# Performance work log

Hardware: AMD Instinct MI355X
Metric: run time of the kernel (lower is better)

Reference implementation:

```python
import jax, jax.numpy as jnp
from jax import lax

D_MODEL = 2048
BATCH = 4
SEQ = 2048
DEPTH = 1
DEC_BATCH = 8
DEC_SEQ = 8
PAST_LEN = 16384
PAGE_SIZE = 128

D_MIX = D_MODEL
D_A = D_MIX // 2
D_B = D_MIX - D_A
HEAD_DIM_A = 128
N_HEADS_A = D_A // HEAD_DIM_A
HEAD_DIM_B = 128
N_HEADS_B = D_B // HEAD_DIM_B
D_IN = 4 * D_A + 3 * D_B
SPLITS = [D_A, 2 * D_A, 3 * D_A, 4 * D_A, 4 * D_A + D_B, 4 * D_A + 2 * D_B]
D_FF = 5632
GLA_CHUNK = 32
Q_BLOCK = 128
N_MOD = 9
SB_BIAS_INIT = -9.0
EPS = 1e-6


def rmsnorm(x, g):
    xf = x.astype(jnp.float32)
    y = xf * lax.rsqrt(jnp.mean(xf * xf, axis=-1, keepdims=True) + EPS)
    return (y * g.astype(jnp.float32)).astype(x.dtype)


def head_rmsnorm(o, g):
    of = o.astype(jnp.float32)
    y = of * lax.rsqrt(jnp.mean(of * of, axis=-1, keepdims=True) + EPS)
    return y.reshape(o.shape[0], o.shape[1], -1) * g.astype(jnp.float32)


def modulate(h, shift, scale):
    return h * (1.0 + scale[:, None, :]) + shift[:, None, :]


def swiglu(h, w_gate, w_up, w_down):
    return (jax.nn.silu(h @ w_gate) * (h @ w_up)) @ w_down


def forget_lower_bounds(lb_logits):
    logits = jnp.concatenate([lb_logits.astype(jnp.float32), jnp.zeros((1, lb_logits.shape[1]), jnp.float32)], axis=0)
    return jnp.cumsum(jax.nn.softmax(logits, axis=0), axis=0)[:lb_logits.shape[0]]


def gated_linear_recurrence(q, k, v, logf, s0, chunk):
    B, T, H, DK = q.shape
    DV = v.shape[-1]
    n = T // chunk

    def to_chunks(a):
        return a.reshape(B, n, chunk, H, a.shape[-1]).transpose(1, 0, 2, 3, 4)

    causal = jnp.tril(jnp.ones((chunk, chunk), dtype=bool))

    def step(s, xs):
        qi, ki, vi, fi = xs
        b = jnp.cumsum(fi, axis=1)
        b_last = b[:, -1:]
        q_dec = qi * jnp.exp(b)
        k_inv = ki * jnp.exp(-b)
        k_end = ki * jnp.exp(b_last - b)
        a = jnp.einsum('bthk,bshk->bhts', q_dec, k_inv)
        a = jnp.where(causal, a, 0.0)
        o = jnp.einsum('bhts,bshv->bthv', a, vi) + jnp.einsum('bthk,bhkv->bthv', q_dec, s)
        s = jnp.exp(b_last[:, 0])[..., None] * s + jnp.einsum('bshk,bshv->bhkv', k_end, vi)
        return s, o

    s_fin, o = lax.scan(step, s0, (to_chunks(q), to_chunks(k), to_chunks(v), to_chunks(logf)))
    return o.transpose(1, 0, 2, 3, 4).reshape(B, T, H, DV), s_fin


def stick_breaking_block(q, k_segs, v_segs, q_pos, k_pos, bias):
    qf = q.astype(jnp.float32) * (HEAD_DIM_B ** -0.5)
    z = jnp.concatenate([jnp.einsum('bqhd,bkhd->bhqk', qf, kk.astype(jnp.float32)) for kk in k_segs], axis=-1)
    z = z + bias.astype(jnp.float32)[None, :, None, None]
    visible = k_pos[None, :] < q_pos[:, None]
    log1mb = jnp.where(visible, jax.nn.log_sigmoid(-z), 0.0)
    rev = lax.cumsum(log1mb, axis=3, reverse=True)
    a = jnp.exp(jnp.where(visible, z + rev, -jnp.inf))
    out = 0.0
    off = 0
    for vv in v_segs:
        L = vv.shape[1]
        out = out + jnp.einsum('bhqk,bkhd->bqhd', a[..., off:off + L], vv.astype(jnp.float32))
        off += L
    return out


def stick_breaking(q, k, v, k_past, v_past, bias):
    Tq = q.shape[1]
    past = 0 if k_past is None else k_past.shape[1]
    pos = jnp.arange(past + Tq, dtype=jnp.int32)
    outs = []
    for start in range(0, Tq, Q_BLOCK):
        end = min(start + Q_BLOCK, Tq)
        k_segs = ([] if k_past is None else [k_past]) + [k[:, :end]]
        v_segs = ([] if v_past is None else [v_past]) + [v[:, :end]]
        outs.append(stick_breaking_block(q[:, start:end], k_segs, v_segs,
                                         pos[past + start:past + end], pos[:past + end], bias))
    return jnp.concatenate(outs, axis=1)


def token_mixer(h, lb, s0, k_past, v_past, chunk, w_in, g_out_a, g_out_b, b_sb, w_out):
    B, T, _ = h.shape
    proj = h @ w_in
    q_a, f_a, i_a, g_a, q_b, k_b, v_b = jnp.split(proj, SPLITS, axis=-1)

    def heads_a(t):
        return t.reshape(B, T, N_HEADS_A, HEAD_DIM_A)

    def heads_b(t):
        return t.reshape(B, T, N_HEADS_B, HEAD_DIM_B)

    f = lb + (1.0 - lb) * jax.nn.sigmoid(f_a.astype(jnp.float32))
    o_a, s_fin = gated_linear_recurrence(
        heads_a(q_a.astype(jnp.float32)) * (HEAD_DIM_A ** -0.5),
        heads_a(1.0 - f), heads_a(i_a.astype(jnp.float32)), heads_a(jnp.log(f)),
        s0.astype(jnp.float32), chunk)
    o_a = head_rmsnorm(o_a, g_out_a).astype(h.dtype) * jax.nn.silu(g_a)

    kh, vh = heads_b(k_b), heads_b(v_b)
    o_b = head_rmsnorm(stick_breaking(heads_b(q_b), kh, vh, k_past, v_past, b_sb), g_out_b).astype(h.dtype)

    out = jnp.concatenate([o_a, o_b], axis=-1) @ w_out
    return out, s_fin.astype(s0.dtype), kh, vh


def decoder_layer(x, c, lb, s0, k_past, v_past, chunk,
                  norm_ffn1, norm_mix, norm_ffn2, w_mod, b_mod,
                  w_ffn1_gate, w_ffn1_up, w_ffn1_down,
                  w_in, g_out_a, g_out_b, b_sb, w_out,
                  w_ffn2_gate, w_ffn2_up, w_ffn2_down):
    mod = jax.nn.silu(c) @ w_mod + b_mod
    sh1, sc1, ga1, sh2, sc2, ga2, sh3, sc3, ga3 = jnp.split(mod, N_MOD, axis=-1)
    h = modulate(rmsnorm(x, norm_ffn1), sh1, sc1)
    x = x + 0.5 * ga1[:, None, :] * swiglu(h, w_ffn1_gate, w_ffn1_up, w_ffn1_down)
    h = modulate(rmsnorm(x, norm_mix), sh2, sc2)
    m, s_fin, k_new, v_new = token_mixer(h, lb, s0, k_past, v_past, chunk, w_in, g_out_a, g_out_b, b_sb, w_out)
    x = x + ga2[:, None, :] * m
    h = modulate(rmsnorm(x, norm_ffn2), sh3, sc3)
    x = x + 0.5 * ga3[:, None, :] * swiglu(h, w_ffn2_gate, w_ffn2_up, w_ffn2_down)
    return x, s_fin, k_new, v_new


def final_norm(x, c, norm_final, w_final_mod, b_final_mod):
    shift, scale = jnp.split(jax.nn.silu(c) @ w_final_mod + b_final_mod, 2, axis=-1)
    return modulate(rmsnorm(x, norm_final), shift, scale)


def setup_inputs(seed: int = 0) -> dict:
    key = jax.random.key(seed)
    it = iter(jax.random.split(key, 40))

    def nrm(shape, std):
        return std * jax.random.normal(next(it), shape, dtype=jnp.float32)

    n_pages = PAST_LEN // PAGE_SIZE
    n_used = DEC_BATCH * n_pages
    n_phys = n_used + max(1, n_used // 4)
    page_table = jax.random.permutation(next(it), n_phys)[:n_used].reshape(DEC_BATCH, n_pages).astype(jnp.int32)
    sd = D_MODEL ** -0.5
    return {
        "x_prompt": nrm((BATCH, SEQ, D_MODEL), 1.0),
        "x_sample": nrm((DEC_BATCH, DEC_SEQ, D_MODEL), 1.0),
        "cache_k": nrm((DEPTH, n_phys, PAGE_SIZE, N_HEADS_B, HEAD_DIM_B), 1.0),
        "cache_v": nrm((DEPTH, n_phys, PAGE_SIZE, N_HEADS_B, HEAD_DIM_B), 1.0),
        "state_hgrn": nrm((DEPTH, DEC_BATCH, N_HEADS_A, HEAD_DIM_A, HEAD_DIM_A), 0.4),
        "page_table": page_table,
        "c_prompt": nrm((BATCH, D_MODEL), 1.0),
        "c_sample": nrm((DEC_BATCH, D_MODEL), 1.0),
        "lb_logits": nrm((DEPTH, D_A), 0.1),
        "norm_ffn1": 1.0 + nrm((DEPTH, D_MODEL), 0.02),
        "norm_mix": 1.0 + nrm((DEPTH, D_MODEL), 0.02),
        "norm_ffn2": 1.0 + nrm((DEPTH, D_MODEL), 0.02),
        "w_mod": nrm((DEPTH, D_MODEL, N_MOD * D_MODEL), 0.5 * sd),
        "b_mod": nrm((DEPTH, N_MOD * D_MODEL), 0.02),
        "w_ffn1_gate": nrm((DEPTH, D_MODEL, D_FF), sd),
        "w_ffn1_up": nrm((DEPTH, D_MODEL, D_FF), sd),
        "w_ffn1_down": nrm((DEPTH, D_FF, D_MODEL), D_FF ** -0.5),
        "w_in": nrm((DEPTH, D_MODEL, D_IN), sd),
        "g_out_a": 1.0 + nrm((DEPTH, D_A), 0.02),
        "g_out_b": 1.0 + nrm((DEPTH, D_B), 0.02),
        "b_sb": SB_BIAS_INIT + nrm((DEPTH, N_HEADS_B), 0.1),
        "w_out": nrm((DEPTH, D_MIX, D_MODEL), D_MIX ** -0.5),
        "w_ffn2_gate": nrm((DEPTH, D_MODEL, D_FF), sd),
        "w_ffn2_up": nrm((DEPTH, D_MODEL, D_FF), sd),
        "w_ffn2_down": nrm((DEPTH, D_FF, D_MODEL), D_FF ** -0.5),
        "norm_final": 1.0 + nrm((D_MODEL,), 0.02),
        "w_final_mod": nrm((D_MODEL, 2 * D_MODEL), 0.5 * sd),
        "b_final_mod": nrm((2 * D_MODEL,), 0.02),
    }


def reference(x_prompt, x_sample, cache_k, cache_v, state_hgrn, page_table, c_prompt, c_sample,
              lb_logits, norm_ffn1, norm_mix, norm_ffn2, w_mod, b_mod,
              w_ffn1_gate, w_ffn1_up, w_ffn1_down, w_in, g_out_a, g_out_b, b_sb, w_out,
              w_ffn2_gate, w_ffn2_up, w_ffn2_down, norm_final, w_final_mod, b_final_mod):
    lbs = forget_lower_bounds(lb_logits)
    xp, xs = x_prompt, x_sample
    n_dec = x_sample.shape[0]
    s0_prompt = jnp.zeros((x_prompt.shape[0], N_HEADS_A, HEAD_DIM_A, HEAD_DIM_A), x_prompt.dtype)
    chunk_prompt = min(GLA_CHUNK, x_prompt.shape[1])
    chunk_sample = x_sample.shape[1]
    kp_l, vp_l, sp_l, ks_l, vs_l, ss_l = [], [], [], [], [], []
    for l in range(DEPTH):
        lw = (norm_ffn1[l], norm_mix[l], norm_ffn2[l], w_mod[l], b_mod[l],
              w_ffn1_gate[l], w_ffn1_up[l], w_ffn1_down[l],
              w_in[l], g_out_a[l], g_out_b[l], b_sb[l], w_out[l],
              w_ffn2_gate[l], w_ffn2_up[l], w_ffn2_down[l])
        xp, sp, kp, vp = decoder_layer(xp, c_prompt, lbs[l], s0_prompt, None, None, chunk_prompt, *lw)
        k_past = jnp.take(cache_k[l], page_table, axis=0).reshape(n_dec, -1, N_HEADS_B, HEAD_DIM_B)
        v_past = jnp.take(cache_v[l], page_table, axis=0).reshape(n_dec, -1, N_HEADS_B, HEAD_DIM_B)
        xs, ss, ks, vs = decoder_layer(xs, c_sample, lbs[l], state_hgrn[l], k_past, v_past, chunk_sample, *lw)
        kp_l.append(kp); vp_l.append(vp); sp_l.append(sp)
        ks_l.append(ks); vs_l.append(vs); ss_l.append(ss)
    y_prompt = final_norm(xp, c_prompt, norm_final, w_final_mod, b_final_mod)
    y_sample = final_norm(xs, c_sample, norm_final, w_final_mod, b_final_mod)
    k_prompt = jnp.stack(kp_l)
    v_prompt = jnp.stack(vp_l)
    k_sample = jnp.stack(ks_l)
    v_sample = jnp.stack(vs_l)
    s_prompt = jnp.stack(sp_l)
    s_sample = jnp.stack(ss_l)
    return (y_prompt, y_sample, k_prompt, v_prompt, k_sample, v_sample, s_prompt, s_sample)
```

## Files before the change

### kernel.hip

```cpp
#include <hip/hip_runtime.h>
#include <cstdio>
#include <cstdint>

constexpr int DM = 2048, SEQ = 2048, NB = 4, MP = NB * SEQ  , DECB = 8, DECT = 8, MS = DECB * DECT  ;
constexpr int MREAL = MP + MS  , MPAD = 8448  ;
constexpr int DFF = 5632, DIN = 7168, NMODC = 9 * DM  , NFMODC = 2 * DM;
constexpr int DA = 1024, NHEAD = 8, HD = 128, PAST = 16384, PAGE = 128, NPAGES = PAST / PAGE  ;
constexpr float EPS = 1e-6f, QSCALE = 0.08838834764831845f  ;
constexpr float LOG2E = 1.4426950408889634f, LN2 = 0.6931471805599453f;
constexpr size_t OFF_YP = 0, OFF_YS = OFF_YP + (size_t)MP * DM, OFF_KP = OFF_YS + (size_t)MS * DM, OFF_VP = OFF_KP + (size_t)MP * DA,
                 OFF_KS = OFF_VP + (size_t)MP * DA, OFF_VS = OFF_KS + (size_t)MS * DA, OFF_SP = OFF_VS + (size_t)MS * DA,
                 OFF_SS = OFF_SP + (size_t)NB * NHEAD * HD * HD, OUT_TOTAL = OFF_SS + (size_t)DECB * NHEAD * HD * HD;
enum { I_XP = 0, I_XS, I_CK, I_CV, I_ST, I_PT, I_CP, I_CS, I_LB, I_N1, I_NM, I_N2, I_WMOD, I_BMOD, I_WG1, I_WU1, I_WD1, I_WIN, I_GOA, I_GOB, I_BSB, I_WOUT,
       I_WG2, I_WU2, I_WD2, I_NF, I_WFM, I_BFM, N_IN };
constexpr size_t MiB = 1u << 20;
constexpr size_t WS_CTL = 0, CTL_BYTES = 1 * MiB;
constexpr size_t WS_MOD = 1 * MiB;
constexpr size_t WS_FMOD = 2 * MiB;
constexpr size_t WS_LBV = 3 * MiB;
constexpr size_t WS_WGU1 = 4 * MiB, WS_WD1 = 48 * MiB, WS_WIN = 70 * MiB, WS_WOUT = 98 * MiB, WS_WGU2 = 106 * MiB, WS_WD2 = 150 * MiB;
constexpr size_t WS_XN = 172 * MiB;
constexpr size_t WS_H = 206 * MiB;
constexpr size_t WS_X = 298 * MiB;
constexpr size_t WS_QA = 364 * MiB, WS_IA = 381 * MiB, WS_GA = 398 * MiB, WS_QB = 415 * MiB, WS_KB = 432 * MiB, WS_VB = 449 * MiB;
// ... 265 lines not shown
#undef PG8_WAIT_V
#undef PG8_WAIT_L
#undef PG8_BAR
#undef PG8_SCHED
}
}

constexpr int NTHR = 512, NWAVES = 8;
constexpr int LDS_BYTES = 155648;

#define IN_F(i) ((const float*)a.in[i])
#define WS_F(off) ((float*)(a.ws + (off)))
#define WS_B(off) ((bf16*)(a.ws + (off)))

__device__ __forceinline__ void phase_mod(ArgsRef a, LAS unsigned char* lds, int bid, int nblk) {
    const int tid = tid_opaque(), lane = tid & 63, w = tid >> 6;
    LAS float* sc = (LAS float*)lds;
    LAS float* red = (LAS float*)(lds + 98304);
    for (int i = tid; i < 12 * DM; i += NTHR) { const int b = i >> 11, k = i & 2047; const float c = b < 4 ? IN_F(I_CP)[b * DM + k] : IN_F(I_CS)[(b - 4) * DM + k]; sc[i] = silu_f(c); }
    if (bid == 0) for (int i = tid; i < DA; i += NTHR) WS_F(WS_LBV)[i] = sigmoid_f(IN_F(I_LB)[i]);
    __syncthreads();
    for (int u = bid; u < 176; u += nblk) {
        const bool fm = u >= 144; const int n0 = (fm ? u - 144 : u) * 128, ld = fm ? NFMODC : NMODC;
        const float* W = fm ? IN_F(I_WFM) : IN_F(I_WMOD); const float* bias = fm ? IN_F(I_BFM) : IN_F(I_BMOD); float* outp = fm ? WS_F(WS_FMOD) : WS_F(WS_MOD);
        f32x2 acc[12];
#pragma unroll
        for (int b = 0; b < 12; ++b) acc[b] = (f32x2){0.f, 0.f};
        const float* wp = W + (size_t)(w * 256) * ld + n0 + 2 * lane;
        for (int k = 0; k < 256; k += 4) {
            const f32x2 w0 = *(const f32x2*)(wp + (size_t)(k + 0) * ld), w1 = *(const f32x2*)(wp + (size_t)(k + 1) * ld), w2 = *(const f32x2*)(wp + (size_t)(k + 2) * ld), w3 = *(const f32x2*)(wp + (size_t)(k + 3) * ld);
#pragma unroll
            for (int b = 0; b < 12; ++b) { const f32x4 s = *(const LAS f32x4*)(sc + b * DM + w * 256 + k); acc[b] += w0 * s.x + w1 * s.y + w2 * s.z + w3 * s.w; }
        }
#pragma unroll
        for (int b = 0; b < 12; ++b) *(LAS f32x2*)(red + (w * 12 + b) * 128 + 2 * lane) = acc[b];
        __syncthreads();
        for (int i = tid; i < 12 * 128; i += NTHR) { const int b = i >> 7, c = i & 127; float s = 0.f;
#pragma unroll
            for (int ww = 0; ww < 8; ++ww) s += red[(ww * 12 + b) * 128 + c];
            outp[(size_t)b * ld + n0 + c] = s + bias[n0 + c]; }
        __syncthreads();
    }
}

__device__ __forceinline__ void cvt_item(const float* W, int K, int N, bf16* WT, int k0, int n0, int drow0, LAS float* scr, int lane) {
#pragma unroll 8
    for (int i = 0; i < 32; ++i) { const int kk = 2 * i + (lane >> 5); scr[kk * 33 + (lane & 31)] = W[(size_t)(k0 + kk) * N + n0 + (lane & 31)]; }
    LDS_WAIT(); asm volatile("" ::: "memory");
    const int c = lane & 7;
#pragma unroll
    for (int j = 0; j < 4; ++j) { const int n = (lane >> 3) + 8 * j; const LAS float* s = scr + (8 * c) * 33 + n;
        v4u o; o.x = pk2(s[0 * 33], s[1 * 33]); o.y = pk2(s[2 * 33], s[3 * 33]); o.z = pk2(s[4 * 33], s[5 * 33]); o.w = pk2(s[6 * 33], s[7 * 33]);
        *(GAS v4u*)(WT + (size_t)(drow0 + n) * K + k0 + 8 * c) = o; }
    LDS_WAIT(); asm volatile("" ::: "memory");
}
__device__ __forceinline__ void cvt_matrix(const float* W, int K, int N, bf16* WT, int mode, LAS float* scr, int gw, int ngw, int lane) {
    const int nblk = N / 32, nitems = (K / 64) * nblk;
    for (int it = gw; it < nitems; it += ngw) { const int kb = it / nblk, nb = it % nblk, n0 = 32 * nb;
        const int drow0 = mode == 0 ? n0 : ((n0 >> 7) * 256 + (mode == 2 ? 128 : 0) + (n0 & 127));
        cvt_item(W, K, N, WT, 64 * kb, n0, drow0, scr, lane); }
}
template <int SEL> __device__ __forceinline__ void phase_cvt(ArgsRef a, LAS unsigned char* lds, int bid, int nblk) {
    const int tid = tid_opaque(), lane = tid & 63, w = tid >> 6;
    LAS float* scr = (LAS float*)(lds + w * 16384);
    const int gw = bid * NWAVES + w, ngw = nblk * NWAVES;
    if constexpr (SEL == 0) { cvt_matrix(IN_F(I_WG1), DM, DFF, WS_B(WS_WGU1), 1, scr, gw, ngw, lane); cvt_matrix(IN_F(I_WU1), DM, DFF, WS_B(WS_WGU1), 2, scr, gw, ngw, lane); }
    if constexpr (SEL == 1) { cvt_matrix(IN_F(I_WD1), DFF, DM, WS_B(WS_WD1), 0, scr, gw, ngw, lane);
                              cvt_matrix(IN_F(I_WIN), DM, DIN, WS_B(WS_WIN), 0, scr, gw, ngw, lane); cvt_matrix(IN_F(I_WOUT), DM, DM, WS_B(WS_WOUT), 0, scr, gw, ngw, lane); }
    if constexpr (SEL == 2) { cvt_matrix(IN_F(I_WG2), DM, DFF, WS_B(WS_WGU2), 1, scr, gw, ngw, lane); cvt_matrix(IN_F(I_WU2), DM, DFF, WS_B(WS_WGU2), 2, scr, gw, ngw, lane);
                              cvt_matrix(IN_F(I_WD2), DFF, DM, WS_B(WS_WD2), 0, scr, gw, ngw, lane); }
}

template <bool SRC_F32> struct NormRaw { f32x4 f[SRC_F32 ? 8 : 1]; v4u h[SRC_F32 ? 1 : 4]; };
template <bool SRC_F32> __device__ __forceinline__ void norm_issue(NormRaw<SRC_F32>& R, ArgsRef a, int r, int lane) {
    if constexpr (SRC_F32) { const float* xrow = r < MP ? IN_F(I_XP) + (size_t)r * DM : IN_F(I_XS) + (size_t)(r - MP) * DM; const GAS f32x4* p = (const GAS f32x4*)xrow + 2 * lane;
#pragma unroll
        for (int j = 0; j < 4; ++j) { R.f[2 * j] = p[128 * j]; R.f[2 * j + 1] = p[128 * j + 1]; } }
    else { const GAS v4u* p = (const GAS v4u*)(WS_B(WS_X) + (size_t)r * DM) + lane;
#pragma unroll
        for (int j = 0; j < 4; ++j) R.h[j] = p[64 * j]; }
}
template <bool FINAL, bool SRC_F32> __device__ __forceinline__ void norm_finish(const NormRaw<SRC_F32>& R, ArgsRef a, int r, int lane, const float* gvec, const float* shp, const float* scp) {
    f32x4 v[8];
#pragma unroll
    for (int j = 0; j < 4; ++j) {
// ... 210 lines not shown
        const float b = xs ? xs[(size_t)row * DM + c] : bf2f(X[o]);
        X[o] = (bf16)f2bf(b + scale * gate[(size_t)(4 + (row >> 3)) * NMODC + c] * v); } };
struct SEpiProj { unsigned char* ws; float* out; int col0; __device__ __forceinline__ void operator()(int row, int col, float v, float) const { proj_store_sample(ws, out, row, col0 + col, v); } };

template <int WHICH, bool PROBE = false> __device__ __forceinline__ void phase_gemm(ArgsRef a, LAS unsigned char* lds, int bid, int nblk) {
    bf16* const Xo = PROBE ? (bf16*)(a.ws + WS_PART + 200 * MiB) : WS_B(WS_X);
    using namespace pg8;
    if constexpr (WHICH == 1 || WHICH == 5) {
        const bf16* W = WS_B(WHICH == 1 ? WS_WGU1 : WS_WGU2);
        Gemm g{WS_B(WS_XN), W, MP, 2 * DFF, DM}; StaticOrder S; S.init(MP, 2 * DFF, nblk, bid);
        EpiSwiGLU E{WS_B(WS_H), DFF};
        gemm_phase<EpiSwiGLU, StaticOrder, true, true>(lds, g, S, E);
        for (int j = bid - nblk / 2; j >= 0 && j < DFF / 32; j += nblk / 2) { const int n0 = 32 * j, wrow = (n0 >> 7) * 256 + (n0 & 127);
            SEpiSwiGLU SE{WS_B(WS_H), n0};
            sgemm64_unit<true>(WS_B(WS_XN) + (size_t)MP * DM, DM, W + (size_t)wrow * DM, W + (size_t)(wrow + 128) * DM, lds, SE); }
        if constexpr (WHICH == 1) { if (bid >= nblk / 2) { __syncthreads(); phase_cvt<1>(a, lds, bid - nblk / 2, nblk - nblk / 2); } }
    } else if constexpr (WHICH == 2 || WHICH == 6) {
        const bf16* W = WS_B(WHICH == 2 ? WS_WD1 : WS_WD2);
        Gemm g{WS_B(WS_H), W, MP, DM, DFF}; StaticOrder S; S.init(MP, DM, nblk, bid);
        EpiResid<WHICH == 2> E{WHICH == 2 ? (const void*)IN_F(I_XP) : (const void*)WS_B(WS_X), Xo, WS_F(WS_MOD) + (WHICH == 2 ? 2 : 8) * DM, 0.5f};
        gemm_phase<EpiResid<WHICH == 2>, StaticOrder, true, true>(lds, g, S, E);
        if (!PROBE) for (int j = bid; j < DM / 32; j += nblk) {
            SEpiResid SE{WHICH == 2 ? IN_F(I_XS) : nullptr, WS_B(WS_X), WS_F(WS_MOD) + (WHICH == 2 ? 2 : 8) * DM, 0.5f, 32 * j};
            sgemm64_unit<false>(WS_B(WS_H) + (size_t)MP * DFF, DFF, W + (size_t)(32 * j) * DFF, W, lds, SE); }
    } else if constexpr (WHICH == 3) {
        Gemm g{WS_B(WS_XN), WS_B(WS_WIN), MP, DIN, DM}; StaticOrder S; S.init(MP, DIN, nblk, bid);
        EpiProj E{a.ws, WS_F(WS_LF), a.out, WS_F(WS_LBV)};
        gemm_phase<EpiProj, StaticOrder, true, true>(lds, g, S, E);
        for (int j = bid - nblk / 2; j >= 0 && j < DIN / 32; j += nblk / 2) {
            SEpiProj SE{a.ws, a.out, 32 * j};
            sgemm64_unit<false>(WS_B(WS_XN) + (size_t)MP * DM, DM, WS_B(WS_WIN) + (size_t)(32 * j) * DM, WS_B(WS_WIN), lds, SE); }
// ... 34 lines not shown
}

constexpr int HG_BUF = 25600, HG_QD = 0, HG_KI = 8192, HG_VV = 16384, HG_DEC = 24576, HG_SSX = 2 * HG_BUF;

__device__ __forceinline__ void hgrn_chain_prompt(ArgsRef a, LAS unsigned char* lds, int u) {
    const int tid = tid_opaque(), lane = tid & 63, w = __builtin_amdgcn_readfirstlane(tid >> 6);
    const int b = u >> 3, h = u & 7, row00 = b * SEQ;
    const bf16* IA = WS_B(WS_IA); const bf16* GA = WS_B(WS_GA);
    constexpr int NCH = SEQ / 32;
    if (w >= 4) {
        const int pt = tid - 256;
        const bf16* QD = WS_B(WS_QD); const bf16* KI = WS_B(WS_KI); const float* DEC = WS_F(WS_DEC) + (size_t)u * 64 * HD;
        const int row0 = pt >> 4, ch = pt & 15;
        const size_t gsrc = (size_t)(row00 + row0) * DA + h * HD + 8 * ch;
        const unsigned ld0 = off_a(row0, ch), ld1 = off_a(row0 + 16, ch);
        v4u rA[6], rB[6]; float dA = 0.f, dB = 0.f;
#define HG_LOAD(R, D, cc) do { const size_t o_ = gsrc + (size_t)(cc) * 32 * DA; R[0] = *(const v4u*)(QD + o_); R[1] = *(const v4u*)(QD + o_ + 16 * DA); R[2] = *(const v4u*)(KI + o_); R[3] = *(const v4u*)(KI + o_ + 16 * DA); \
            R[4] = *(const v4u*)(IA + o_); R[5] = *(const v4u*)(IA + o_ + 16 * DA); if (pt < 128) D = DEC[(size_t)(cc) * HD + pt]; } while (0)
#define HG_WRITE(R, D, cc) do { LAS unsigned char* b_ = lds + ((cc) & 1) * HG_BUF; *(LAS v4u*)(b_ + HG_QD + ld0) = R[0]; *(LAS v4u*)(b_ + HG_QD + ld1) = R[1]; *(LAS v4u*)(b_ + HG_KI + ld0) = R[2]; *(LAS v4u*)(b_ + HG_KI + ld1) = R[3]; \
            *(LAS v4u*)(b_ + HG_VV + ld0) = R[4]; *(LAS v4u*)(b_ + HG_VV + ld1) = R[5]; if (pt < 128) *(LAS float*)(b_ + HG_DEC + 4 * pt) = D; } while (0)
        HG_LOAD(rA, dA, 0); HG_LOAD(rB, dB, 1);
        for (int c = 0; c < NCH; c += 2) {
            HG_WRITE(rA, dA, c); if (c + 2 < NCH) HG_LOAD(rA, dA, c + 2);
            __syncthreads();
            HG_WRITE(rB, dB, c + 1); if (c + 3 < NCH) HG_LOAD(rB, dB, c + 3);
            __syncthreads();
        }
#undef HG_LOAD
#undef HG_WRITE
        __syncthreads();
    } else {
        const int r = lane & 31, hh = lane >> 5, q4 = (lane & 15) >> 2, p4 = lane & 3, blk = (lane >> 4) & 1;
        int pb[4];
#pragma unroll
        for (int x = 0; x < 4; ++x) pb[x] = (int)(2048u * (r >> 3) + 64u * (r & 7) + 16u * ((unsigned)x ^ ((r >> 2) & 3)) + 8u * hh);
        const int vp0 = (int)(64u * (4 * hh + q4) + 16u * ((2 * blk + (p4 >> 1)) ^ ((0u + hh) & 3)) + 8u * (p4 & 1));
        const int vp1 = (int)(2048u + 64u * (4 * hh + q4) + 16u * ((2 * blk + (p4 >> 1)) ^ ((2u + hh) & 3)) + 8u * (p4 & 1));
        const int nb0 = (int)(2048u * hh + 64u * q4 + 16u * ((2 * blk + (p4 >> 1)) ^ ((2u * hh) & 3)) + 8u * (p4 & 1));
        const int nb1 = (int)(2048u * hh + 64u * (4 + q4) + 16u * ((2 * blk + (p4 >> 1)) ^ ((2u * hh + 1) & 3)) + 8u * (p4 & 1));
        const int tm = r - 4 * hh;
        f32x16 S[4];
#pragma unroll
        for (int kt = 0; kt < 4; ++kt)
#pragma unroll
            for (int i = 0; i < 16; ++i) S[kt][i] = 0.f;
        f32x16 oprev;
#pragma unroll
        for (int i = 0; i < 16; ++i) oprev[i] = 0.f;
        const float* gwv = IN_F(I_GOA) + h * HD + 32 * w;
        __syncthreads();
        for (int c = 0; c < NCH; ++c) {
            const LAS unsigned char* buf = lds + (c & 1) * HG_BUF;
            if (c > 0) {
                const LAS float* sx = (const LAS float*)(lds + HG_SSX) + ((c - 1) & 1) * 128 + r;
                const float ss = (sx[0] + sx[32]) + (sx[64] + sx[96]);
                const float rstd = 1.0f / sqrtf(ss * (1.f / HD) + EPS);
                const size_t row = (size_t)(row00 + 32 * (c - 1) + r);
#pragma unroll
                for (int g = 0; g < 4; ++g) { const int dv = 32 * w + 8 * g + 4 * hh; const f32x4 gv = *(const f32x4*)(gwv + 8 * g + 4 * hh);
                    const v2u gt = *(const v2u*)(GA + row * DA + h * HD + dv);
                    v2u o2; o2.x = cvtpk(oprev[4 * g] * rstd * gv.x * bflo(gt.x), oprev[4 * g + 1] * rstd * gv.y * bfhi(gt.x));
                    o2.y = cvtpk(oprev[4 * g + 2] * rstd * gv.z * bflo(gt.y), oprev[4 * g + 3] * rstd * gv.w * bfhi(gt.y));
                    *(v2u*)(WS_B(WS_OM) + row * DM + h * HD + dv) = o2; }
            }
            bf16x8 qd[8];
#pragma unroll
            for (int ks = 0; ks < 8; ++ks) { const v2u lo = *(const LAS v2u*)(buf + HG_QD + pb[2 * (ks & 1)] + 512 * (ks >> 1)), hi = *(const LAS v2u*)(buf + HG_QD + pb[2 * (ks & 1) + 1] + 512 * (ks >> 1));
                qd[ks] = __builtin_bit_cast(bf16x8, (v4u){lo.x, lo.y, hi.x, hi.y}); }
            f32x16 at;
#pragma unroll
            for (int i = 0; i < 16; ++i) at[i] = 0.f;
#pragma unroll
            for (int ks = 0; ks < 8; ++ks) { const v2u lo = *(const LAS v2u*)(buf + HG_KI + pb[2 * (ks & 1)] + 512 * (ks >> 1)), hi = *(const LAS v2u*)(buf + HG_KI + pb[2 * (ks & 1) + 1] + 512 * (ks >> 1));
                at = MFMA32(__builtin_bit_cast(bf16x8, (v4u){lo.x, lo.y, hi.x, hi.y}), qd[ks], at); }
            f32x16 o;
#pragma unroll
            for (int i = 0; i < 16; ++i) o[i] = 0.f;
#pragma unroll
// ... 11 lines not shown
              for (int kt = 0; kt < 4; ++kt) {
                  const LAS unsigned char* ki = buf + HG_KI + 512 * kt;
                  const s16x4 k0 = vtr(ki + nb0), k1 = vtr(ki + nb1), k2 = vtr(ki + nb0 + 4096), k3 = vtr(ki + nb1 + 4096);
                  S[kt] = MFMA32(__builtin_shufflevector(k0, k1, 0, 1, 2, 3, 4, 5, 6, 7), vf0, S[kt]);
                  S[kt] = MFMA32(__builtin_shufflevector(k2, k3, 0, 1, 2, 3, 4, 5, 6, 7), vf1, S[kt]);
#pragma unroll
                  for (int g = 0; g < 4; ++g) { const f32x4 dc = *(const LAS f32x4*)(buf + HG_DEC + 4 * (32 * kt + 8 * g + 4 * hh));
                      S[kt][4 * g] *= dc.x; S[kt][4 * g + 1] *= dc.y; S[kt][4 * g + 2] *= dc.z; S[kt][4 * g + 3] *= dc.w; }
              } }
            { float ss = 0.f;
#pragma unroll
              for (int i = 0; i < 16; ++i) ss += o[i] * o[i];
              ss += __shfl_xor(ss, 32);
              if (hh == 0) ((LAS float*)(lds + HG_SSX))[(c & 1) * 128 + w * 32 + r] = ss; }
            oprev = o;
            __syncthreads();
        }
        {
            const LAS float* sx = (const LAS float*)(lds + HG_SSX) + ((NCH - 1) & 1) * 128 + r;
            const float ss = (sx[0] + sx[32]) + (sx[64] + sx[96]);
            const float rstd = 1.0f / sqrtf(ss * (1.f / HD) + EPS);
            const size_t row = (size_t)(row00 + 32 * (NCH - 1) + r);
#pragma unroll
            for (int g = 0; g < 4; ++g) { const int dv = 32 * w + 8 * g + 4 * hh; const f32x4 gv = *(const f32x4*)(gwv + 8 * g + 4 * hh);
                const v2u gt = *(const v2u*)(GA + row * DA + h * HD + dv);
                v2u o2; o2.x = cvtpk(oprev[4 * g] * rstd * gv.x * bflo(gt.x), oprev[4 * g + 1] * rstd * gv.y * bfhi(gt.x));
                o2.y = cvtpk(oprev[4 * g + 2] * rstd * gv.z * bflo(gt.y), oprev[4 * g + 3] * rstd * gv.w * bfhi(gt.y));
                *(v2u*)(WS_B(WS_OM) + row * DM + h * HD + dv) = o2; }
        }
        float* sout = a.out + OFF_SP + (size_t)u * HD * HD;
#pragma unroll
        for (int kt = 0; kt < 4; ++kt)
#pragma unroll
            for (int i = 0; i < 16; ++i) sout[(size_t)(32 * kt + (i & 3) + 8 * (i >> 2) + 4 * hh) * HD + 32 * w + r] = S[kt][i];
    }
}
struct SbLane {
    int kb0, kb1;
    int vb0, vb1;
    bf16x8 nu0, nu1;
};
__device__ __forceinline__ SbLane sb_lane_init(int lane) {
    SbLane L; const unsigned r = lane & 31, h = lane >> 5, q = (lane & 15) >> 2, p = lane & 3, blk = (lane >> 4) & 1;
// ... 56 lines not shown
    const bf16* QB = WS_B(WS_QB); const bf16* KB = WS_B(WS_KB); const bf16* VB = WS_B(WS_VB);
    LAS unsigned char* qfl = lds + 65536 + w * 8192 + lane * 16;
    { const bf16* qp = QB + (size_t)(b * SEQ + q0 + (lane & 31)) * DA + h * HD + 8 * (lane >> 5);
#pragma unroll
      for (int s = 0; s < 8; ++s) *(LAS bf16x8*)(qfl + 1024 * s) = *(const bf16x8*)(qp + 16 * s); }
    const float bias2 = IN_F(I_BSB)[h] * LOG2E;
    f32x16 o[4];
#pragma unroll
    for (int c = 0; c < 4; ++c)
#pragma unroll
        for (int r = 0; r < 16; ++r) o[c][r] = 0.f;
    float R = 0.f; const int tq = (lane & 31) - 4 * (lane >> 5);
    const int key0 = tid >> 4, ch = tid & 15;
    const size_t gsrc = (size_t)(b * SEQ + key0) * DA + h * HD + 8 * ch;
    const unsigned ldst = off_a(key0 & 31, ch);
    v4u kr[2], vr[2];
    int j = 4 * qb + 3;
#define SBM_LOAD(jj) do { const size_t o_ = gsrc + (size_t)(jj) * 64 * DA; kr[0] = *(const v4u*)(KB + o_); vr[0] = *(const v4u*)(VB + o_); kr[1] = *(const v4u*)(KB + o_ + 32 * DA); vr[1] = *(const v4u*)(VB + o_ + 32 * DA); } while (0)
#define SBM_WRITE(buf) do { LAS unsigned char* b_ = lds + (buf) * 32768; *(LAS v4u*)(b_ + ldst) = kr[0]; *(LAS v4u*)(b_ + 8192 + ldst) = kr[1]; *(LAS v4u*)(b_ + 16384 + ldst) = vr[0]; *(LAS v4u*)(b_ + 16384 + 8192 + ldst) = vr[1]; } while (0)
    SBM_LOAD(j); SBM_WRITE(0);
    __syncthreads();
    int cur = 0;
    for (; j >= 0; --j) {
        if (j > 0) SBM_LOAD(j - 1);
        const LAS unsigned char* kb_ = lds + cur * 32768; const LAS unsigned char* vb_ = kb_ + 16384;
#pragma unroll 1
        for (int tt = 1; tt >= 0; --tt) { const int ti = 2 * j + tt;
            if (ti <= idiag) sbm_step(kb_ + tt * 8192, vb_ + tt * 8192, qfl, 1024, bias2, L, o, R, lane, ti == idiag ? tq : 64); }
        if (j > 0) SBM_WRITE(cur ^ 1);
        __syncthreads();
        cur ^= 1;
    }
#undef SBM_LOAD
#undef SBM_WRITE
    sbm_finish(a, o, b * SEQ + q0 + (lane & 31), h, lane);
}


constexpr int SEGK = 256, NSEG = PAST / SEGK, PART_STRIDE = 132;
__device__ __forceinline__ void sbm_unit_sample(ArgsRef a, LAS unsigned char* lds, int b, int seg) {
    const int tid = tid_opaque(), lane = tid & 63, w = __builtin_amdgcn_readfirstlane(tid >> 6);
    const SbLane L = sb_lane_init(lane);
    LAS unsigned char* kimg = lds + w * 16384; LAS unsigned char* vimg = kimg + 8192;
    LAS unsigned char* qreg = lds + 131072 + w * 2048;
    LAS unsigned char* zchunk = lds + 131072 + 16384 + w * 16;
    const int r = lane & 31, hh = lane >> 5;
    if (r < 8) { const bf16* qp = WS_B(WS_QB) + (size_t)(MP + b * DECT + r) * DA + w * HD + 8 * hh;
// ... 69 lines not shown
        const float ss = wave_sum(o0 * o0 + o1 * o1);
        const float rstd = 1.0f / sqrtf(ss * (1.f / HD) + EPS);
        const float* gw = IN_F(I_GOB) + h * HD; bf16* dst = WS_B(WS_OM) + (size_t)(MP + b * DECT + i) * DM + DA + h * HD;
        dst[lane] = (bf16)f2bf(o0 * rstd * gw[lane]); dst[64 + lane] = (bf16)f2bf(o1 * rstd * gw[64 + lane]);
    }
}

constexpr int CTL_MIXQ = 4096;
__device__ __forceinline__ int queue_next(ArgsRef a, LAS unsigned char* lds, int tid, int qword) {
    LAS int* slot = (LAS int*)(lds + LDS_BYTES - 64);
    __syncthreads();
    if (tid == 0) *slot = (int)__hip_atomic_fetch_add((unsigned*)(a.ws + WS_CTL) + qword, 1u, __ATOMIC_RELAXED, __HIP_MEMORY_SCOPE_AGENT);
    __syncthreads();
    return *slot;
}
__device__ __forceinline__ void phase_mixer(ArgsRef a, LAS unsigned char* lds, int bid, int nblk, int qword = CTL_MIXQ, int ulo = 0, int uhi = 1 << 30) {
    const int tid = tid_opaque();
    constexpr int U0 = 32, U2 = U0 + 256 + DECB * NSEG, U3 = U2 + 64;
    static_assert(DECB * NSEG == 512, "two streaming units per prompt block");
    for (;;) {
        const int u = queue_next(a, lds, tid, qword) + ulo;
        if (u >= U3 || u >= uhi) break;
        if (u < U0) hgrn_chain_prompt(a, lds, u);
        else if (u < U2) { const int k = u - U0, g = k / 3, r3 = k - 3 * g;
            if (r3 == 0) sbm_unit_prompt(a, lds, g & 31, 7 - (g >> 5));
            else { const int v = 2 * g + r3 - 1; sbm_unit_sample(a, lds, v & 7, NSEG - 1 - (v >> 3)); } }
        else hgrn_unit(a, lds, 32 + (u - U2));
    }
}

enum { PH_MOD = 0, PH_CVT, PH_NORM1, PH_G1, PH_G2, PH_NORM2, PH_G3, PH_MIX, PH_G4, PH_NORM3, PH_G5, PH_G6, PH_FINAL, N_PHASES };

template <int PH> __device__ __forceinline__ void run_phase(ArgsRef a, LAS unsigned char* lds, int bid, int nblk) {
    if constexpr (PH == PH_MOD) phase_mod(a, lds, bid, nblk);
    else if constexpr (PH == PH_CVT) phase_cvt<0>(a, lds, bid, nblk);
    else if constexpr (PH == PH_NORM1) phase_norm<false, true>(a, bid, nblk, IN_F(I_N1), WS_F(WS_MOD), NMODC, 0 * DM, 1 * DM);
    else if constexpr (PH == PH_G1) phase_gemm<1>(a, lds, bid, nblk);
    else if constexpr (PH == PH_G2) phase_gemm<2>(a, lds, bid, nblk);
    else if constexpr (PH == PH_NORM2) phase_norm<false, false>(a, bid, nblk, IN_F(I_NM), WS_F(WS_MOD), NMODC, 3 * DM, 4 * DM);
    else if constexpr (PH == PH_G3) phase_gemm<3>(a, lds, bid, nblk);
    else if constexpr (PH == PH_MIX) phase_mixer(a, lds, bid, nblk);
// ... 78 lines not shown

__device__ __forceinline__ ArgsPtr args_opaque(ArgsPtr p) { asm volatile("" : "+s"(p)); return p; }
__global__ void __launch_bounds__(NTHR, 2) mega_fwd(Args a_) {
    extern __shared__ __attribute__((aligned(16))) unsigned char lds_raw[];
    LAS unsigned char* lds = (LAS unsigned char*)lds_raw;
    const int bid = (int)blockIdx.x, nblk = (int)gridDim.x;
    ArgsPtr kp = (ArgsPtr)__builtin_amdgcn_kernarg_segment_ptr();
#define a (*args_opaque(kp))
    if (threadIdx.x < 16) ((LAS unsigned*)(lds + LDS_BAR_OFF))[threadIdx.x] = 0u;
    __syncthreads();
    XcdBarrier bar = xcd_barrier_post((unsigned*)(a.ws + WS_CTL), (volatile LAS unsigned*)(lds + LDS_BAR_OFF));
    run_phase<PH_MOD>(a, lds, bid, nblk);
    __syncthreads();
    run_phase<PH_CVT>(a, lds, bid, nblk);
    xcd_barrier(bar);
#ifdef PROBE_DUP_P0
    run_phase<PH_MOD>(a, lds, bid, nblk);
    __syncthreads();
    run_phase<PH_CVT>(a, lds, bid, nblk);
    xcd_barrier(bar);
#endif
    run_phase<PH_NORM1>(a, lds, bid, nblk);
    xcd_barrier(bar);
#ifdef PROBE_DUP_N1
    run_phase<PH_NORM1>(a, lds, bid, nblk);
    xcd_barrier(bar);
#endif
    run_phase<PH_G1>(a, lds, bid, nblk);
    xcd_barrier(bar);
#ifdef PROBE_DUP_G1
// ... 15 lines not shown
    run_phase<PH_G3>(a, lds, bid, nblk);
    xcd_barrier(bar);
#ifdef PROBE_DUP_G3
    run_phase<PH_G3>(a, lds, bid, nblk);
    xcd_barrier(bar);
#endif
    phase_hprep(a, bid, nblk);
    xcd_barrier(bar);
#ifdef PROBE_DUP_HP
    phase_hprep(a, bid, nblk);
    xcd_barrier(bar);
#endif
    run_phase<PH_MIX>(a, lds, bid, nblk);
    xcd_barrier(bar);
#ifdef PROBE_DUP_MIX
    phase_mixer(a, lds, bid, nblk, CTL_MIXQ + 64, PROBE_MIX_LO, PROBE_MIX_HI);
    xcd_barrier(bar);
#endif
    phase_sbcombine(a, bid, nblk);
    xcd_barrier(bar);
#ifdef PROBE_DUP_CB
    phase_sbcombine(a, bid, nblk);
    xcd_barrier(bar);
#endif
    run_phase<PH_G4>(a, lds, bid, nblk);
    xcd_barrier(bar);
#ifdef PROBE_DUP_G4
    phase_gemm<4, true>(a, lds, bid, nblk);
    xcd_barrier(bar);
#endif
    run_phase<PH_NORM3>(a, lds, bid, nblk);
// ... 35 lines not shown
```

Baseline: 1.877 ms.

## Deepen prefetch in mod, cvt, HGRN and stick-breaking loops; rebalance weight conversion

The modulation GEMV now batches sixteen weight-row loads per step before consuming them. The weight conversion loads two tiles into registers before storing either, and W_out and W_d2 conversion are moved into later phases (the W_d2 part into the sample-group work of GEMM 5) to even out idle time. The HGRN chunk loader and the stick-breaking K/V streaming use deeper register prefetch (four and two buffered stages), and HGRN hoists its gate vectors and prefetches gate rows one chunk ahead. New probe hooks are added too. The cost is higher register pressure, which may lower occupancy.

Result: no change. 1.872 ms (-0.2%).

```diff
diff --git a/kernel.hip b/kernel.hip
--- a/kernel.hip
+++ b/kernel.hip
@@ -303,38 +303,52 @@
 #define WS_B(off) ((bf16*)(a.ws + (off)))
 
 __device__ __forceinline__ void phase_mod(ArgsRef a, LAS unsigned char* lds, int bid, int nblk) {
-    const int tid = tid_opaque(), lane = tid & 63, w = tid >> 6;
     LAS float* sc = (LAS float*)lds;
     LAS float* red = (LAS float*)(lds + 98304);
-    for (int i = tid; i < 12 * DM; i += NTHR) { const int b = i >> 11, k = i & 2047; const float c = b < 4 ? IN_F(I_CP)[b * DM + k] : IN_F(I_CS)[(b - 4) * DM + k]; sc[i] = silu_f(c); }
-    if (bid == 0) for (int i = tid; i < DA; i += NTHR) WS_F(WS_LBV)[i] = sigmoid_f(IN_F(I_LB)[i]);
+    { const unsigned tid = (unsigned)tid_opaque();
+      for (unsigned i = tid; i < 12u * DM; i += NTHR) { const unsigned b = i >> 11, k = i & 2047u; const float c = b < 4u ? IN_F(I_CP)[b * DM + k] : IN_F(I_CS)[(b - 4u) * DM + k]; sc[i] = silu_f(c); }
+      if (bid == 0) for (unsigned i = tid; i < (unsigned)DA; i += NTHR) WS_F(WS_LBV)[i] = sigmoid_f(IN_F(I_LB)[i]); }
     __syncthreads();
     for (int u = bid; u < 176; u += nblk) {
         const bool fm = u >= 144; const int n0 = (fm ? u - 144 : u) * 128, ld = fm ? NFMODC : NMODC;
         const float* W = fm ? IN_F(I_WFM) : IN_F(I_WMOD); const float* bias = fm ? IN_F(I_BFM) : IN_F(I_BMOD); float* outp = fm ? WS_F(WS_FMOD) : WS_F(WS_MOD);
-        f32x2 acc[12];
-#pragma unroll
-        for (int b = 0; b < 12; ++b) acc[b] = (f32x2){0.f, 0.f};
-        const float* wp = W + (size_t)(w * 256) * ld + n0 + 2 * lane;
-        for (int k = 0; k < 256; k += 4) {
-            const f32x2 w0 = *(const f32x2*)(wp + (size_t)(k + 0) * ld), w1 = *(const f32x2*)(wp + (size_t)(k + 1) * ld), w2 = *(const f32x2*)(wp + (size_t)(k + 2) * ld), w3 = *(const f32x2*)(wp + (size_t)(k + 3) * ld);
-#pragma unroll
-            for (int b = 0; b < 12; ++b) { const f32x4 s = *(const LAS f32x4*)(sc + b * DM + w * 256 + k); acc[b] += w0 * s.x + w1 * s.y + w2 * s.z + w3 * s.w; }
+        {
+            const int tid = tid_opaque(), lane = tid & 63, wu = __builtin_amdgcn_readfirstlane(tid >> 6);
+            f32x2 acc[12];
+#pragma unroll
+            for (int b = 0; b < 12; ++b) acc[b] = (f32x2){0.f, 0.f};
+            const float* wbase = W + (size_t)(wu * 256) * ld + n0;
+            const LAS float* scw = sc + wu * 256;
+#pragma unroll 1
+            for (int k = 0; k < 256; k += 16) {
+                f32x2 wv[16];
+#pragma unroll
+                for (int i = 0; i < 16; ++i) wv[i] = *(const f32x2*)(wbase + (size_t)(k + i) * ld + 2 * lane);
+#pragma unroll
+                for (int q = 0; q < 4; ++q)
+#pragma unroll
+                    for (int b = 0; b < 12; ++b) { const f32x4 s = *(const LAS f32x4*)(scw + b * DM + k + 4 * q); acc[b] += wv[4 * q] * s.x + wv[4 * q + 1] * s.y + wv[4 * q + 2] * s.z + wv[4 * q + 3] * s.w; }
+            }
+#pragma unroll
+            for (int b = 0; b < 12; ++b) *(LAS f32x2*)(red + (wu * 12 + b) * 128 + 2 * lane) = acc[b];
         }
-#pragma unroll
-        for (int b = 0; b < 12; ++b) *(LAS f32x2*)(red + (w * 12 + b) * 128 + 2 * lane) = acc[b];
         __syncthreads();
-        for (int i = tid; i < 12 * 128; i += NTHR) { const int b = i >> 7, c = i & 127; float s = 0.f;
+        { const int tid = tid_opaque();
+          for (int i = tid; i < 12 * 128; i += NTHR) { const int b = i >> 7, c = i & 127; float s = 0.f;
 #pragma unroll
             for (int ww = 0; ww < 8; ++ww) s += red[(ww * 12 + b) * 128 + c];
-            outp[(size_t)b * ld + n0 + c] = s + bias[n0 + c]; }
+            outp[(size_t)b * ld + n0 + c] = s + bias[n0 + c]; } }
         __syncthreads();
     }
 }
 
-__device__ __forceinline__ void cvt_item(const float* W, int K, int N, bf16* WT, int k0, int n0, int drow0, LAS float* scr, int lane) {
-#pragma unroll 8
-    for (int i = 0; i < 32; ++i) { const int kk = 2 * i + (lane >> 5); scr[kk * 33 + (lane & 31)] = W[(size_t)(k0 + kk) * N + n0 + (lane & 31)]; }
+__device__ __forceinline__ void cvt_load(float (&v)[32], const float* W, int N, int k0, int n0, int lane) {
+#pragma unroll
+    for (int i = 0; i < 32; ++i) v[i] = W[(size_t)(k0 + 2 * i + (lane >> 5)) * N + n0 + (lane & 31)];
+}
+__device__ __forceinline__ void cvt_store(const float (&v)[32], int K, bf16* WT, int k0, int drow0, LAS float* scr, int lane) {
+#pragma unroll
+    for (int i = 0; i < 32; ++i) scr[(2 * i + (lane >> 5)) * 33 + (lane & 31)] = v[i];
     LDS_WAIT(); asm volatile("" ::: "memory");
     const int c = lane & 7;
 #pragma unroll
@@ -345,19 +359,25 @@
 }
 __device__ __forceinline__ void cvt_matrix(const float* W, int K, int N, bf16* WT, int mode, LAS float* scr, int gw, int ngw, int lane) {
     const int nblk = N / 32, nitems = (K / 64) * nblk;
-    for (int it = gw; it < nitems; it += ngw) { const int kb = it / nblk, nb = it % nblk, n0 = 32 * nb;
-        const int drow0 = mode == 0 ? n0 : ((n0 >> 7) * 256 + (mode == 2 ? 128 : 0) + (n0 & 127));
-        cvt_item(W, K, N, WT, 64 * kb, n0, drow0, scr, lane); }
+    for (int it = gw; it < nitems; it += 2 * ngw) {
+        const int it2 = it + ngw; const bool two = it2 < nitems;
+        const int kb = it / nblk, n0 = 32 * (it % nblk), kb2 = it2 / nblk, n02 = 32 * (it2 % nblk);
+        float va[32], vb[32];
+        cvt_load(va, W, N, 64 * kb, n0, lane);
+        if (two) cvt_load(vb, W, N, 64 * kb2, n02, lane);
+        cvt_store(va, K, WT, 64 * kb, mode == 0 ? n0 : ((n0 >> 7) * 256 + (mode == 2 ? 128 : 0) + (n0 & 127)), scr, lane);
+        if (two) cvt_store(vb, K, WT, 64 * kb2, mode == 0 ? n02 : ((n02 >> 7) * 256 + (mode == 2 ? 128 : 0) + (n02 & 127)), scr, lane);
+    }
 }
 template <int SEL> __device__ __forceinline__ void phase_cvt(ArgsRef a, LAS unsigned char* lds, int bid, int nblk) {
     const int tid = tid_opaque(), lane = tid & 63, w = tid >> 6;
     LAS float* scr = (LAS float*)(lds + w * 16384);
     const int gw = bid * NWAVES + w, ngw = nblk * NWAVES;
     if constexpr (SEL == 0) { cvt_matrix(IN_F(I_WG1), DM, DFF, WS_B(WS_WGU1), 1, scr, gw, ngw, lane); cvt_matrix(IN_F(I_WU1), DM, DFF, WS_B(WS_WGU1), 2, scr, gw, ngw, lane); }
-    if constexpr (SEL == 1) { cvt_matrix(IN_F(I_WD1), DFF, DM, WS_B(WS_WD1), 0, scr, gw, ngw, lane);
-                              cvt_matrix(IN_F(I_WIN), DM, DIN, WS_B(WS_WIN), 0, scr, gw, ngw, lane); cvt_matrix(IN_F(I_WOUT), DM, DM, WS_B(WS_WOUT), 0, scr, gw, ngw, lane); }
+    if constexpr (SEL == 1) { cvt_matrix(IN_F(I_WD1), DFF, DM, WS_B(WS_WD1), 0, scr, gw, ngw, lane); cvt_matrix(IN_F(I_WIN), DM, DIN, WS_B(WS_WIN), 0, scr, gw, ngw, lane); }
     if constexpr (SEL == 2) { cvt_matrix(IN_F(I_WG2), DM, DFF, WS_B(WS_WGU2), 1, scr, gw, ngw, lane); cvt_matrix(IN_F(I_WU2), DM, DFF, WS_B(WS_WGU2), 2, scr, gw, ngw, lane);
-                              cvt_matrix(IN_F(I_WD2), DFF, DM, WS_B(WS_WD2), 0, scr, gw, ngw, lane); }
+                              cvt_matrix(IN_F(I_WOUT), DM, DM, WS_B(WS_WOUT), 0, scr, gw, ngw, lane); }
+    if constexpr (SEL == 3) { cvt_matrix(IN_F(I_WD2), DFF, DM, WS_B(WS_WD2), 0, scr, gw, ngw, lane); }
 }
 
 template <bool SRC_F32> struct NormRaw { f32x4 f[SRC_F32 ? 8 : 1]; v4u h[SRC_F32 ? 1 : 4]; };
@@ -598,7 +618,7 @@
         for (int j = bid - nblk / 2; j >= 0 && j < DFF / 32; j += nblk / 2) { const int n0 = 32 * j, wrow = (n0 >> 7) * 256 + (n0 & 127);
             SEpiSwiGLU SE{WS_B(WS_H), n0};
             sgemm64_unit<true>(WS_B(WS_XN) + (size_t)MP * DM, DM, W + (size_t)wrow * DM, W + (size_t)(wrow + 128) * DM, lds, SE); }
-        if constexpr (WHICH == 1) { if (bid >= nblk / 2) { __syncthreads(); phase_cvt<1>(a, lds, bid - nblk / 2, nblk - nblk / 2); } }
+        if (bid >= nblk / 2) { __syncthreads(); phase_cvt<WHICH == 1 ? 1 : 3>(a, lds, bid - nblk / 2, nblk - nblk / 2); }
     } else if constexpr (WHICH == 2 || WHICH == 6) {
         const bf16* W = WS_B(WHICH == 2 ? WS_WD1 : WS_WD2);
         Gemm g{WS_B(WS_H), W, MP, DM, DFF}; StaticOrder S; S.init(MP, DM, nblk, bid);
@@ -663,16 +683,20 @@
         const int row0 = pt >> 4, ch = pt & 15;
         const size_t gsrc = (size_t)(row00 + row0) * DA + h * HD + 8 * ch;
         const unsigned ld0 = off_a(row0, ch), ld1 = off_a(row0 + 16, ch);
-        v4u rA[6], rB[6]; float dA = 0.f, dB = 0.f;
+        v4u rA[6], rB[6], rC[6], rD[6]; float dA = 0.f, dB = 0.f, dC = 0.f, dD = 0.f;
 #define HG_LOAD(R, D, cc) do { const size_t o_ = gsrc + (size_t)(cc) * 32 * DA; R[0] = *(const v4u*)(QD + o_); R[1] = *(const v4u*)(QD + o_ + 16 * DA); R[2] = *(const v4u*)(KI + o_); R[3] = *(const v4u*)(KI + o_ + 16 * DA); \
             R[4] = *(const v4u*)(IA + o_); R[5] = *(const v4u*)(IA + o_ + 16 * DA); if (pt < 128) D = DEC[(size_t)(cc) * HD + pt]; } while (0)
 #define HG_WRITE(R, D, cc) do { LAS unsigned char* b_ = lds + ((cc) & 1) * HG_BUF; *(LAS v4u*)(b_ + HG_QD + ld0) = R[0]; *(LAS v4u*)(b_ + HG_QD + ld1) = R[1]; *(LAS v4u*)(b_ + HG_KI + ld0) = R[2]; *(LAS v4u*)(b_ + HG_KI + ld1) = R[3]; \
             *(LAS v4u*)(b_ + HG_VV + ld0) = R[4]; *(LAS v4u*)(b_ + HG_VV + ld1) = R[5]; if (pt < 128) *(LAS float*)(b_ + HG_DEC + 4 * pt) = D; } while (0)
-        HG_LOAD(rA, dA, 0); HG_LOAD(rB, dB, 1);
-        for (int c = 0; c < NCH; c += 2) {
-            HG_WRITE(rA, dA, c); if (c + 2 < NCH) HG_LOAD(rA, dA, c + 2);
+        HG_LOAD(rA, dA, 0); HG_LOAD(rB, dB, 1); HG_LOAD(rC, dC, 2); HG_LOAD(rD, dD, 3);
+        for (int c = 0; c < NCH; c += 4) {
+            HG_WRITE(rA, dA, c); if (c + 4 < NCH) HG_LOAD(rA, dA, c + 4);
             __syncthreads();
-            HG_WRITE(rB, dB, c + 1); if (c + 3 < NCH) HG_LOAD(rB, dB, c + 3);
+            HG_WRITE(rB, dB, c + 1); if (c + 5 < NCH) HG_LOAD(rB, dB, c + 5);
+            __syncthreads();
+            HG_WRITE(rC, dC, c + 2); if (c + 6 < NCH) HG_LOAD(rC, dC, c + 6);
+            __syncthreads();
+            HG_WRITE(rD, dD, c + 3); if (c + 7 < NCH) HG_LOAD(rD, dD, c + 7);
             __syncthreads();
         }
 #undef HG_LOAD
@@ -697,20 +721,26 @@
 #pragma unroll
         for (int i = 0; i < 16; ++i) oprev[i] = 0.f;
         const float* gwv = IN_F(I_GOA) + h * HD + 32 * w;
+        f32x4 gvv[4]; v2u gprev[4];
+#pragma unroll
+        for (int g = 0; g < 4; ++g) { gvv[g] = *(const f32x4*)(gwv + 8 * g + 4 * hh); gprev[g] = (v2u){0u, 0u}; }
         __syncthreads();
         for (int c = 0; c < NCH; ++c) {
             const LAS unsigned char* buf = lds + (c & 1) * HG_BUF;
+            v2u gcur[4];
+            { const bf16* gp = GA + (size_t)(row00 + 32 * c + r) * DA + h * HD + 32 * w + 4 * hh;
+#pragma unroll
+              for (int g = 0; g < 4; ++g) gcur[g] = *(const v2u*)(gp + 8 * g); }
             if (c > 0) {
                 const LAS float* sx = (const LAS float*)(lds + HG_SSX) + ((c - 1) & 1) * 128 + r;
                 const float ss = (sx[0] + sx[32]) + (sx[64] + sx[96]);
                 const float rstd = 1.0f / sqrtf(ss * (1.f / HD) + EPS);
-                const size_t row = (size_t)(row00 + 32 * (c - 1) + r);
-#pragma unroll
-                for (int g = 0; g < 4; ++g) { const int dv = 32 * w + 8 * g + 4 * hh; const f32x4 gv = *(const f32x4*)(gwv + 8 * g + 4 * hh);
-                    const v2u gt = *(const v2u*)(GA + row * DA + h * HD + dv);
-                    v2u o2; o2.x = cvtpk(oprev[4 * g] * rstd * gv.x * bflo(gt.x), oprev[4 * g + 1] * rstd * gv.y * bfhi(gt.x));
-                    o2.y = cvtpk(oprev[4 * g + 2] * rstd * gv.z * bflo(gt.y), oprev[4 * g + 3] * rstd * gv.w * bfhi(gt.y));
-                    *(v2u*)(WS_B(WS_OM) + row * DM + h * HD + dv) = o2; }
+                bf16* op = WS_B(WS_OM) + (size_t)(row00 + 32 * (c - 1) + r) * DM + h * HD + 32 * w + 4 * hh;
+#pragma unroll
+                for (int g = 0; g < 4; ++g) { const v2u gt = gprev[g];
+                    v2u o2; o2.x = cvtpk(oprev[4 * g] * rstd * gvv[g].x * bflo(gt.x), oprev[4 * g + 1] * rstd * gvv[g].y * bfhi(gt.x));
+                    o2.y = cvtpk(oprev[4 * g + 2] * rstd * gvv[g].z * bflo(gt.y), oprev[4 * g + 3] * rstd * gvv[g].w * bfhi(gt.y));
+                    *(v2u*)(op + 8 * g) = o2; }
             }
             bf16x8 qd[8];
 #pragma unroll
@@ -752,19 +782,20 @@
               ss += __shfl_xor(ss, 32);
               if (hh == 0) ((LAS float*)(lds + HG_SSX))[(c & 1) * 128 + w * 32 + r] = ss; }
             oprev = o;
+#pragma unroll
+            for (int g = 0; g < 4; ++g) gprev[g] = gcur[g];
             __syncthreads();
         }
         {
             const LAS float* sx = (const LAS float*)(lds + HG_SSX) + ((NCH - 1) & 1) * 128 + r;
             const float ss = (sx[0] + sx[32]) + (sx[64] + sx[96]);
             const float rstd = 1.0f / sqrtf(ss * (1.f / HD) + EPS);
-            const size_t row = (size_t)(row00 + 32 * (NCH - 1) + r);
-#pragma unroll
-            for (int g = 0; g < 4; ++g) { const int dv = 32 * w + 8 * g + 4 * hh; const f32x4 gv = *(const f32x4*)(gwv + 8 * g + 4 * hh);
-                const v2u gt = *(const v2u*)(GA + row * DA + h * HD + dv);
-                v2u o2; o2.x = cvtpk(oprev[4 * g] * rstd * gv.x * bflo(gt.x), oprev[4 * g + 1] * rstd * gv.y * bfhi(gt.x));
-                o2.y = cvtpk(oprev[4 * g + 2] * rstd * gv.z * bflo(gt.y), oprev[4 * g + 3] * rstd * gv.w * bfhi(gt.y));
-                *(v2u*)(WS_B(WS_OM) + row * DM + h * HD + dv) = o2; }
+            bf16* op = WS_B(WS_OM) + (size_t)(row00 + 32 * (NCH - 1) + r) * DM + h * HD + 32 * w + 4 * hh;
+#pragma unroll
+            for (int g = 0; g < 4; ++g) { const v2u gt = gprev[g];
+                v2u o2; o2.x = cvtpk(oprev[4 * g] * rstd * gvv[g].x * bflo(gt.x), oprev[4 * g + 1] * rstd * gvv[g].y * bfhi(gt.x));
+                o2.y = cvtpk(oprev[4 * g + 2] * rstd * gvv[g].z * bflo(gt.y), oprev[4 * g + 3] * rstd * gvv[g].w * bfhi(gt.y));
+                *(v2u*)(op + 8 * g) = o2; }
         }
         float* sout = a.out + OFF_SP + (size_t)u * HD * HD;
 #pragma unroll
@@ -851,23 +882,27 @@
     const int key0 = tid >> 4, ch = tid & 15;
     const size_t gsrc = (size_t)(b * SEQ + key0) * DA + h * HD + 8 * ch;
     const unsigned ldst = off_a(key0 & 31, ch);
-    v4u kr[2], vr[2];
+    v4u kr[2], vr[2], kr2[2], vr2[2];
     int j = 4 * qb + 3;
-#define SBM_LOAD(jj) do { const size_t o_ = gsrc + (size_t)(jj) * 64 * DA; kr[0] = *(const v4u*)(KB + o_); vr[0] = *(const v4u*)(VB + o_); kr[1] = *(const v4u*)(KB + o_ + 32 * DA); vr[1] = *(const v4u*)(VB + o_ + 32 * DA); } while (0)
-#define SBM_WRITE(buf) do { LAS unsigned char* b_ = lds + (buf) * 32768; *(LAS v4u*)(b_ + ldst) = kr[0]; *(LAS v4u*)(b_ + 8192 + ldst) = kr[1]; *(LAS v4u*)(b_ + 16384 + ldst) = vr[0]; *(LAS v4u*)(b_ + 16384 + 8192 + ldst) = vr[1]; } while (0)
-    SBM_LOAD(j); SBM_WRITE(0);
-    __syncthreads();
-    int cur = 0;
-    for (; j >= 0; --j) {
-        if (j > 0) SBM_LOAD(j - 1);
-        const LAS unsigned char* kb_ = lds + cur * 32768; const LAS unsigned char* vb_ = kb_ + 16384;
-#pragma unroll 1
-        for (int tt = 1; tt >= 0; --tt) { const int ti = 2 * j + tt;
-            if (ti <= idiag) sbm_step(kb_ + tt * 8192, vb_ + tt * 8192, qfl, 1024, bias2, L, o, R, lane, ti == idiag ? tq : 64); }
-        if (j > 0) SBM_WRITE(cur ^ 1);
+#define SBM_LOAD(KR, VR, jj) do { const size_t o_ = gsrc + (size_t)(jj) * 64 * DA; KR[0] = *(const v4u*)(KB + o_); VR[0] = *(const v4u*)(VB + o_); KR[1] = *(const v4u*)(KB + o_ + 32 * DA); VR[1] = *(const v4u*)(VB + o_ + 32 * DA); } while (0)
+#define SBM_WRITE(KR, VR, buf) do { LAS unsigned char* b_ = lds + (buf) * 32768; *(LAS v4u*)(b_ + ldst) = KR[0]; *(LAS v4u*)(b_ + 8192 + ldst) = KR[1]; *(LAS v4u*)(b_ + 16384 + ldst) = VR[0]; *(LAS v4u*)(b_ + 16384 + 8192 + ldst) = VR[1]; } while (0)
+#define SBM_STAGE(jj, cc) do { const LAS unsigned char* kb_ = lds + (cc) * 32768; const LAS unsigned char* vb_ = kb_ + 16384; \
+        _Pragma("unroll 1") for (int tt = 1; tt >= 0; --tt) { const int ti = 2 * (jj) + tt; \
+            if (ti <= idiag) sbm_step(kb_ + tt * 8192, vb_ + tt * 8192, qfl, 1024, bias2, L, o, R, lane, ti == idiag ? tq : 64); } } while (0)
+    SBM_LOAD(kr, vr, j); SBM_WRITE(kr, vr, 0);
+    if (j > 0) SBM_LOAD(kr, vr, j - 1);
+    __syncthreads();
+    for (; j >= 0; j -= 2) {
+        if (j > 1) SBM_LOAD(kr2, vr2, j - 2);
+        SBM_STAGE(j, 0);
+        SBM_WRITE(kr, vr, 1);
         __syncthreads();
-        cur ^= 1;
-    }
+        if (j > 2) SBM_LOAD(kr, vr, j - 3);
+        SBM_STAGE(j - 1, 1);
+        if (j > 1) SBM_WRITE(kr2, vr2, 0);
+        __syncthreads();
+    }
+#undef SBM_STAGE
 #undef SBM_LOAD
 #undef SBM_WRITE
     sbm_finish(a, o, b * SEQ + q0 + (lane & 31), h, lane);
@@ -967,7 +1002,7 @@
     __syncthreads();
     return *slot;
 }
-__device__ __forceinline__ void phase_mixer(ArgsRef a, LAS unsigned char* lds, int bid, int nblk, int qword = CTL_MIXQ, int ulo = 0, int uhi = 1 << 30) {
+__device__ __forceinline__ void phase_mixer(ArgsRef a, LAS unsigned char* lds, int bid, int nblk, int qword = CTL_MIXQ, int ulo = 0, int uhi = 1 << 30, int skip = 0  ) {
     const int tid = tid_opaque();
     constexpr int U0 = 32, U2 = U0 + 256 + DECB * NSEG, U3 = U2 + 64;
     static_assert(DECB * NSEG == 512, "two streaming units per prompt block");
@@ -976,8 +1011,8 @@
         if (u >= U3 || u >= uhi) break;
         if (u < U0) hgrn_chain_prompt(a, lds, u);
         else if (u < U2) { const int k = u - U0, g = k / 3, r3 = k - 3 * g;
-            if (r3 == 0) sbm_unit_prompt(a, lds, g & 31, 7 - (g >> 5));
-            else { const int v = 2 * g + r3 - 1; sbm_unit_sample(a, lds, v & 7, NSEG - 1 - (v >> 3)); } }
+            if (r3 == 0) { if (skip != 2) sbm_unit_prompt(a, lds, g & 31, 7 - (g >> 5)); }
+            else if (skip != 1) { const int v = 2 * g + r3 - 1; sbm_unit_sample(a, lds, v & 7, NSEG - 1 - (v >> 3)); } }
         else hgrn_unit(a, lds, 32 + (u - U2));
     }
 }
@@ -1086,6 +1121,14 @@
     __syncthreads();
     run_phase<PH_CVT>(a, lds, bid, nblk);
     xcd_barrier(bar);
+#ifdef PROBE_DUP_MOD
+    run_phase<PH_MOD>(a, lds, bid, nblk);
+    xcd_barrier(bar);
+#endif
+#ifdef PROBE_DUP_CVT
+    run_phase<PH_CVT>(a, lds, bid, nblk);
+    xcd_barrier(bar);
+#endif
 #ifdef PROBE_DUP_P0
     run_phase<PH_MOD>(a, lds, bid, nblk);
     __syncthreads();
@@ -1131,7 +1174,7 @@
     run_phase<PH_MIX>(a, lds, bid, nblk);
     xcd_barrier(bar);
 #ifdef PROBE_DUP_MIX
-    phase_mixer(a, lds, bid, nblk, CTL_MIXQ + 64, PROBE_MIX_LO, PROBE_MIX_HI);
+    phase_mixer(a, lds, bid, nblk, CTL_MIXQ + 64, PROBE_MIX_LO, PROBE_MIX_HI, PROBE_MIX_SKIP);
     xcd_barrier(bar);
 #endif
     phase_sbcombine(a, bid, nblk);
```
